# Kernel optimization log

Hardware: AMD Instinct MI355X
Metric: run time of the kernel (lower is better)

Reference implementation:

```python
import math
import jax
import jax.numpy as jnp
from jax import lax
import numpy as np

D_MODEL = 1024
BATCH = 2
SEQ = 8192
DEPTH = 1
DEC_BATCH = 32
DEC_SEQ = 4
PAST_LEN = 8192
PAGE_SIZE = 128

HEAD_DIM = 64
N_HEADS = D_MODEL // HEAD_DIM
H_MOBA = N_HEADS // 2
H_NSA = N_HEADS - H_MOBA
H_NSA_KV = 2
NSA_GROUP = H_NSA // H_NSA_KV
W_MOBA = H_MOBA * HEAD_DIM
W_NSA = H_NSA * HEAD_DIM
W_NSA_KV = H_NSA_KV * HEAD_DIM
D_IN = 4 * W_MOBA + 2 * W_NSA + 6 * W_NSA_KV + 3 * H_NSA
MOBA_BLOCK = 256
MOBA_TOPK = 3
CMP_LEN = 32
CMP_STRIDE = 16
CMP_HIDDEN = 2 * HEAD_DIM
SLC_BLOCK = 64
SLC_TOPN = 16
WINDOW = 512
N_BUCKETS = 32
MAX_DISTANCE = 128
Q_BLOCK = 64
RMS_EPS = 1e-6
NEG = -1e30
FORCE = 1e9
TINY = 1e-30


def proj_splits():
    sizes = [W_MOBA] * 4 + [W_NSA] + [W_NSA_KV] * 6 + [3 * H_NSA, W_NSA]
    return [int(s) for s in np.cumsum(sizes)[:-1]]


def rmsnorm(x, gain):
    xf = x.astype(jnp.float32)
    inv = lax.rsqrt(jnp.mean(xf * xf, axis=-1, keepdims=True) + RMS_EPS)
    return (xf * inv).astype(x.dtype) * gain


def masked_softmax(logits, mask):
    logits = jnp.where(mask, logits.astype(jnp.float32), NEG)
    p = jnp.exp(logits - jnp.max(logits, axis=-1, keepdims=True)) * mask
    return p / jnp.maximum(jnp.sum(p, axis=-1, keepdims=True), TINY)


def t5_bucket(rel):
    n = jnp.maximum(rel, 0)
    exact = N_BUCKETS // 2
    nf = jnp.maximum(n, 1).astype(jnp.float32)
    large = exact + (jnp.log(nf / exact) / math.log(MAX_DISTANCE / exact) * (N_BUCKETS - exact)).astype(jnp.int32)
    return jnp.where(n < exact, n, jnp.minimum(large, N_BUCKETS - 1))


def project(x, c, w_ada_l, b_ada_l, gain_l, w_in_l):
    B, T, _ = x.shape
    shift, scale, gate = jnp.split(c @ w_ada_l + b_ada_l, 3, axis=-1)
    h = rmsnorm(x, gain_l) * (1.0 + scale[:, None]) + shift[:, None]
    (q_m, k_m, v_m, z_m, q_n, kc, vc, ks, vs, kw, vw, g_n, z_n) = jnp.split(h @ w_in_l, proj_splits(), axis=-1)
    heads = lambda a: a.reshape(B, T, -1, HEAD_DIM)
    gates = jax.nn.sigmoid(g_n).reshape(B, T, H_NSA, 3)
    return (gate, z_m, z_n, heads(q_m), heads(k_m), heads(v_m), heads(q_n),
            heads(kc), heads(vc), heads(ks), heads(vs), heads(kw), heads(vw), gates)


def moba_keys(k, v):
    B, L, H, Dh = k.shape
    nb = -(-L // MOBA_BLOCK)
    pad = ((0, 0), (0, nb * MOBA_BLOCK - L), (0, 0), (0, 0))
    kb = jnp.pad(k, pad).reshape(B, nb, MOBA_BLOCK, H, Dh)
    vb = jnp.pad(v, pad).reshape(B, nb, MOBA_BLOCK, H, Dh)
    kmean = jnp.mean(kb.astype(jnp.float32), axis=2).astype(k.dtype)
    return kb, vb, kmean


def moba_attend(q, qpos, kb, vb, kmean, bias_tab):
    B, Q, H, Dh = q.shape
    nb = kb.shape[1]
    cur = qpos // MOBA_BLOCK
    s = jnp.einsum('bqhd,bnhd->bhqn', q, kmean).astype(jnp.float32)
    full = jnp.arange(nb, dtype=jnp.int32)[None, :] < cur[:, None]
    top = min(MOBA_TOPK, nb)
    _, idx = lax.top_k(jnp.where(full, s, NEG), top)
    own = jnp.broadcast_to(cur[None, None, :, None], (B, H, Q, 1))
    blocks = jnp.concatenate([idx, own], axis=-1)
    ok = jnp.concatenate([idx < cur[None, None, :, None], jnp.ones_like(own, dtype=bool)], axis=-1)
    bi = jnp.arange(B)[:, None, None, None]
    hi = jnp.arange(H)[None, :, None, None]
    kg = kb[bi, blocks, :, hi]
    vg = vb[bi, blocks, :, hi]
    n = (top + 1) * MOBA_BLOCK
    logits = jnp.einsum('bqhd,bhqnkd->bhqnk', q, kg) * (HEAD_DIM ** -0.5)
    rel = qpos[None, None, :, None, None] - (blocks[..., None] * MOBA_BLOCK + jnp.arange(MOBA_BLOCK, dtype=jnp.int32))
    mask = ok[..., None] & (rel >= 0)
    hh = jnp.arange(H)[None, :, None, None, None]
    logits = logits.astype(jnp.float32) + bias_tab[hh, t5_bucket(rel)].astype(jnp.float32)
    p = masked_softmax(logits.reshape(B, H, Q, n), mask.reshape(B, H, Q, n))
    o = jnp.einsum('bhqn,bhqnd->bqhd', p.astype(vg.dtype), vg.reshape(B, H, Q, n, Dh))
    return o.reshape(B, Q, H * Dh)


def nsa_compress(rows, pe, w1, w2):
    B, L, Hk, Dh = rows.shape
    n_cmp = (L - CMP_LEN) // CMP_STRIDE + 1
    idx = jnp.arange(n_cmp)[:, None] * CMP_STRIDE + jnp.arange(CMP_LEN)[None, :]
    blk = rows[:, idx] + pe[:, None, :]
    blk = jnp.moveaxis(blk, 3, 2).reshape(B, n_cmp, Hk, CMP_LEN * Dh)
    return jax.nn.silu(blk @ w1) @ w2


def nsa_keys(kc_r, vc_r, ks_r, vs_r, pe, kw1, kw2, vw1, vw2):
    B, L, Hk, Dh = ks_r.shape
    kc = nsa_compress(kc_r, pe[0], kw1, kw2)
    vc = nsa_compress(vc_r, pe[1], vw1, vw2)
    n_cmp = kc.shape[1]
    start = jnp.arange(n_cmp, dtype=jnp.int32) * CMP_STRIDE
    cmp_end = start + (CMP_LEN - 1)
    n_slc = -(-L // SLC_BLOCK)
    bstart = jnp.arange(n_slc, dtype=jnp.int32) * SLC_BLOCK
    ov = ((start[:, None] < bstart[None, :] + SLC_BLOCK) & (cmp_end[:, None] >= bstart[None, :])).astype(jnp.float32)
    pad = ((0, 0), (0, n_slc * SLC_BLOCK - L), (0, 0), (0, 0))
    ksb = jnp.pad(ks_r, pad).reshape(B, n_slc, SLC_BLOCK, Hk, Dh)
    vsb = jnp.pad(vs_r, pad).reshape(B, n_slc, SLC_BLOCK, Hk, Dh)
    return kc, vc, cmp_end, ov, ksb, vsb


def nsa_attend(q, gates, qpos, kc, vc, cmp_end, ov, ksb, vsb, kw, vw, kw_pos, bias_tab):
    B, Q = q.shape[:2]
    G = NSA_GROUP
    sc = HEAD_DIM ** -0.5
    qg = q.reshape(B, Q, H_NSA_KV, G, HEAD_DIM)
    bt = bias_tab.reshape(H_NSA_KV, G, N_BUCKETS)
    lc = jnp.einsum('bqkgd,bnkd->bkgqn', qg, kc) * sc
    pc = masked_softmax(lc, (cmp_end[None, :] <= qpos[:, None])[None, None, None])
    o_cmp = jnp.einsum('bkgqn,bnkd->bqkgd', pc.astype(vc.dtype), vc)
    n_slc = ov.shape[1]
    imp = jnp.einsum('bkgqn,ns->bkqs', pc, ov)
    cur = qpos // SLC_BLOCK
    j = jnp.arange(n_slc, dtype=jnp.int32)[None, :]
    avail = j <= cur[:, None]
    forced = (j == 0) | (j == cur[:, None]) | (j == cur[:, None] - 1)
    imp = jnp.where(avail, jnp.where(forced, FORCE, imp), NEG)
    top = min(SLC_TOPN, n_slc)
    _, idx = lax.top_k(imp, top)
    bi = jnp.arange(B)[:, None, None, None]
    ki = jnp.arange(H_NSA_KV)[None, :, None, None]
    ks = ksb[bi, idx, :, ki]
    vs = vsb[bi, idx, :, ki]
    ls = jnp.einsum('bqkgd,bkqnsd->bkgqns', qg, ks) * sc
    rel_s = qpos[None, None, :, None, None] - (idx[..., None] * SLC_BLOCK + jnp.arange(SLC_BLOCK, dtype=jnp.int32))
    mask_s = (idx <= cur[None, None, :, None])[..., None] & (rel_s >= 0)
    kk = jnp.arange(H_NSA_KV)[None, :, None, None, None, None]
    gg = jnp.arange(G)[None, None, :, None, None, None]
    ls = ls.astype(jnp.float32) + bt[kk, gg, t5_bucket(rel_s)[:, :, None]].astype(jnp.float32)
    n = top * SLC_BLOCK
    ps = masked_softmax(ls.reshape(B, H_NSA_KV, G, Q, n), mask_s.reshape(B, H_NSA_KV, 1, Q, n))
    o_slc = jnp.einsum('bkgqn,bkqnd->bqkgd', ps.astype(vs.dtype), vs.reshape(B, H_NSA_KV, Q, n, HEAD_DIM))
    lw = jnp.einsum('bqkgd,bwkd->bkgqw', qg, kw) * sc
    rel_w = qpos[:, None] - kw_pos[None, :]
    mask_w = (rel_w >= 0) & (rel_w < WINDOW) & (kw_pos[None, :] >= 0)
    lw = lw.astype(jnp.float32) + bt[:, :, t5_bucket(rel_w)].astype(jnp.float32)
    pw = masked_softmax(lw, mask_w)
    o_win = jnp.einsum('bkgqw,bwkd->bqkgd', pw.astype(vw.dtype), vw)
    g = gates.reshape(B, Q, H_NSA_KV, G, 3)
    o = g[..., 0:1] * o_cmp + g[..., 1:2] * o_slc + g[..., 2:3] * o_win
    return o.reshape(B, Q, W_NSA)


def mix_out(x, gate, o_m, z_m, o_n, z_n, w_out_l):
    mixed = jnp.concatenate([o_m * jax.nn.silu(z_m), o_n * jax.nn.silu(z_n)], axis=-1)
    return x + gate[:, None, :] * (mixed @ w_out_l)


def prompt_layer(x, c, lp, bias_m, bias_n):
    w_ada_l, b_ada_l, gain_l, w_in_l, pe, kw1, kw2, vw1, vw2, w_out_l = lp
    B, T, _ = x.shape
    (gate, z_m, z_n, q_m, k_m, v_m, q_n, kc_r, vc_r, ks_r, vs_r, kw_r, vw_r, gates) = project(x, c, w_ada_l, b_ada_l, gain_l, w_in_l)
    kb, vb, kmean = moba_keys(k_m, v_m)
    nk = nsa_keys(kc_r, vc_r, ks_r, vs_r, pe, kw1, kw2, vw1, vw2)
    wpad = ((0, 0), (WINDOW, 0), (0, 0), (0, 0))
    kw_pad = jnp.pad(kw_r, wpad)
    vw_pad = jnp.pad(vw_r, wpad)
    nc = T // Q_BLOCK
    chunk = lambda a: jnp.moveaxis(a.reshape(B, nc, Q_BLOCK, *a.shape[2:]), 1, 0)
    pos = jnp.arange(T, dtype=jnp.int32).reshape(nc, Q_BLOCK)

    def step(args):
        qm, qn, g, p = args
        s0 = p[0]
        kw = lax.dynamic_slice_in_dim(kw_pad, s0, WINDOW + Q_BLOCK, axis=1)
        vw = lax.dynamic_slice_in_dim(vw_pad, s0, WINDOW + Q_BLOCK, axis=1)
        kw_pos = s0 - WINDOW + jnp.arange(WINDOW + Q_BLOCK, dtype=jnp.int32)
        o_m = moba_attend(qm, p, kb, vb, kmean, bias_m)
        o_n = nsa_attend(qn, g, p, *nk, kw, vw, kw_pos, bias_n)
        return o_m, o_n

    o_m, o_n = lax.map(step, (chunk(q_m), chunk(q_n), chunk(gates), pos))
    unchunk = lambda o: jnp.moveaxis(o, 0, 1).reshape(B, T, -1)
    x_new = mix_out(x, gate, unchunk(o_m), z_m, unchunk(o_n), z_n, w_out_l)
    wb = min(WINDOW, T)
    return (x_new, jnp.stack([k_m, v_m], axis=2), jnp.stack([kc_r, vc_r, ks_r, vs_r], axis=2),
            jnp.stack([kw_r, vw_r], axis=2)[:, T - wb:])


def sample_layer(x, c, cache_m, cache_n, win_state, page_table, lp, bias_m, bias_n):
    w_ada_l, b_ada_l, gain_l, w_in_l, pe, kw1, kw2, vw1, vw2, w_out_l = lp
    B, S, _ = x.shape
    P = page_table.shape[1] * cache_m.shape[1]
    (gate, z_m, z_n, q_m, k_m, v_m, q_n, kc_r, vc_r, ks_r, vs_r, kw_r, vw_r, gates) = project(x, c, w_ada_l, b_ada_l, gain_l, w_in_l)
    past_m = cache_m[page_table].reshape(B, P, 2, H_MOBA, HEAD_DIM)
    past_n = cache_n[page_table].reshape(B, P, 4, H_NSA_KV, HEAD_DIM)
    cat = lambda past, new: jnp.concatenate([past, new], axis=1)
    qpos = P + jnp.arange(S, dtype=jnp.int32)
# ... rest of the reference not shown
```

## Files before the change

### kernel.hip

```cpp
#include <hip/hip_runtime.h>
#include <stdint.h>
#include <stdio.h>

#ifndef MEGA
#define MEGA 1
#endif
#ifndef REP
#define REP -1
#endif

#define DI __device__ __forceinline__
#define LAS __attribute__((address_space(3)))

typedef __attribute__((ext_vector_type(8))) short bf16x8;
typedef __attribute__((ext_vector_type(4))) short s16x4;
typedef __attribute__((ext_vector_type(16))) float f32x16;
typedef __attribute__((ext_vector_type(4))) float f32x4;
typedef __attribute__((ext_vector_type(8))) float f32x8;
typedef __attribute__((ext_vector_type(8))) __bf16 bf8v;
typedef __attribute__((ext_vector_type(4))) __bf16 bf4v;
typedef unsigned short u16;

constexpr int NP = 16384, NS = 128, NT = NP + NS;
constexpr int DINP = 3968;
constexpr float LOG2E = 1.4426950408889634f;
constexpr size_t O_YP = 0, O_YS = 16777216, O_MKP = 16908288, O_MKS = 33685504, O_NKP = 33816576,
                 O_NKS = 42205184, O_WP = 42270720, O_WS = 42532864;
constexpr size_t al256(size_t x) { return (x + 255) & ~(size_t)255; }
constexpr size_t WS_BAR = 0;
constexpr size_t WS_CTR = 16384;
constexpr size_t WS_ZERO_BYTES = 32768;
constexpr size_t WS_MOD = 32768;
constexpr size_t WS_WTIN = al256(WS_MOD + (size_t)34 * 3072 * 4);
constexpr size_t WS_WTOUT = al256(WS_WTIN + (size_t)DINP * 1024 * 2);
constexpr size_t WS_WC1K = al256(WS_WTOUT + (size_t)1024 * 1024 * 2);
constexpr size_t WS_WC1V = al256(WS_WC1K + (size_t)128 * 2048 * 2);
constexpr size_t WS_WC2K = al256(WS_WC1V + (size_t)128 * 2048 * 2);
constexpr size_t WS_WC2V = al256(WS_WC2K + (size_t)64 * 128 * 2);
constexpr size_t WS_KMP = al256(WS_WC2V + (size_t)64 * 128 * 2);
constexpr size_t WS_KMS = al256(WS_KMP + (size_t)2 * 32 * 4 * 512 * 4);
constexpr size_t WS_H = al256(WS_KMS + (size_t)32 * 32 * 512 * 4);
constexpr size_t WS_QM = al256(WS_H + (size_t)NT * 1024 * 2);
constexpr size_t WS_ZM = al256(WS_QM + (size_t)NT * 512 * 2);
constexpr size_t WS_QN = al256(WS_ZM + (size_t)NT * 512 * 2);
constexpr size_t WS_ZN = al256(WS_QN + (size_t)NT * 512 * 2);
constexpr size_t WS_GATES = al256(WS_ZN + (size_t)NT * 512 * 2);
constexpr size_t WS_KMB = al256(WS_GATES + (size_t)NT * 24 * 4);
constexpr size_t WS_VMB = al256(WS_KMB + (size_t)2 * 8 * 8192 * 64 * 2);
constexpr size_t WS_KSB = al256(WS_VMB + (size_t)2 * 8 * 8192 * 64 * 2);
constexpr size_t WS_VSB = al256(WS_KSB + (size_t)2 * 2 * 8192 * 64 * 2);
constexpr size_t WS_KWB = al256(WS_VSB + (size_t)2 * 2 * 8192 * 64 * 2);
constexpr size_t WS_VWB = al256(WS_KWB + (size_t)2 * 2 * 8192 * 64 * 2);
constexpr size_t WS_CKB = al256(WS_VWB + (size_t)2 * 2 * 8192 * 64 * 2);
constexpr size_t WS_CVB = al256(WS_CKB + (size_t)34 * 2 * 512 * 64 * 2);
constexpr size_t WS_MIXED = al256(WS_CVB + (size_t)34 * 2 * 512 * 64 * 2);
constexpr size_t WS_XNEW = al256(WS_MIXED + (size_t)NT * 1024 * 2);
constexpr size_t WS_SEL = al256(WS_XNEW + (size_t)NT * 1024 * 4);
constexpr size_t WS_LIST = al256(WS_SEL + (size_t)2 * 8 * 8192 * 4);
constexpr size_t WS_PART = al256(WS_LIST + (size_t)2 * 8 * 32 * 8192 * 2);
constexpr size_t WS_END0 = al256(WS_PART + (size_t)2 * 8 * 8192 * 3 * 68 * 4);
constexpr size_t WS_LUTG = WS_END0;
constexpr size_t WS_END = al256(WS_LUTG + (size_t)16 * 2 * 768 * 4);
constexpr size_t WS_MCNT = WS_CTR + 4096;

constexpr int LDS_BYTES = 66560;
constexpr int NTHREADS = 256;

struct Params {
    const float *x_p, *x_s, *c_p, *c_s, *cache_m, *cache_n, *win_state;
    const int* page_table;
    const float *w_ada, *b_ada, *norm_gain, *w_in, *cmp_pe, *k_w1, *k_w2, *v_w1, *v_w2, *w_out, *rel_bias, *final_gain;
    float* out;
    unsigned char* ws;
};

DI bf16x8 cvt8(f32x4 a, f32x4 b) {
    f32x8 v = {a.x, a.y, a.z, a.w, b.x, b.y, b.z, b.w};
    return __builtin_bit_cast(bf16x8, __builtin_convertvector(v, bf8v));
}
DI uint2 cvt4(float a, float b, float c, float d) {
    f32x4 v = {a, b, c, d};
    return __builtin_bit_cast(uint2, __builtin_convertvector(v, bf4v));
}
DI u16 cvt1(float a) { __bf16 h = (__bf16)a; return __builtin_bit_cast(u16, h); }
DI float bf2f(u16 u) { return __uint_as_float((unsigned)u << 16); }
DI float fexp2(float x) { return __builtin_amdgcn_exp2f(x); }
DI float silu_f(float z) { return z / (1.f + __expf(-z)); }
DI float sigmoid_f(float z) { return 1.f / (1.f + __expf(-z)); }
DI int crow(int i, int h) { return (i & 3) + 8 * (i >> 2) + 4 * h; }
DI f32x16 mfma32(bf16x8 a, bf16x8 b, f32x16 c) { return __builtin_amdgcn_mfma_f32_32x32x16_bf16(a, b, c, 0, 0, 0); }
DI float wave_sum(float v) {
#pragma unroll
    for (int o = 1; o < 64; o <<= 1) v += __shfl_xor(v, o);
    return v;
}
DI int opaque(int v) { asm volatile("" : "+v"(v)); return v; }
DI int opaque_s(int v) { asm volatile("" : "+s"(v)); return v; }
DI f32x16 zero16() { f32x16 z; for (int i = 0; i < 16; ++i) z[i] = 0.f; return z; }
DI s16x4 tr_read(const char* p) {
    return __builtin_amdgcn_ds_read_tr16_b64_v4i16((LAS s16x4*)(LAS char*)p);
}

#define XB_TMO      128
#define XB_XCNT(j)  (256  + 64 * (j))
#define XB_XSUB(j)  (1280 + 64 * (j))
#define XB_XGEN(j)  (2304 + 64 * (j))
#define XB_TOP      3328
#define XB_TOPGEN   3392
#define XCD_BAR_WORDS 3456
#define XB_SPIN_CAP (1u << 22)

DI unsigned xb_ld(unsigned* p)              { return __hip_atomic_load(p, __ATOMIC_RELAXED, __HIP_MEMORY_SCOPE_AGENT); }
DI unsigned xb_add(unsigned* p, unsigned v) { return __hip_atomic_fetch_add(p, v, __ATOMIC_RELAXED, __HIP_MEMORY_SCOPE_AGENT); }
DI unsigned xb_xcc_id() { return (unsigned)__builtin_amdgcn_s_getreg((3 << 11) | 20) & 0xFu; }
#define XB_SPIN(cond, bar) do { unsigned _sp = 0; while (cond) { __builtin_amdgcn_s_sleep(1); \
    if ((++_sp & 255u) == 0u) { if (xb_ld(&(bar)[XB_TMO])) break; if (_sp > XB_SPIN_CAP) { atomicAdd(&(bar)[XB_TMO], 1u); break; } } } } while (0)

struct XcdBarrier { unsigned* bar; unsigned x; volatile LAS unsigned* st; };

DI XcdBarrier xcd_barrier_post(unsigned* bar, volatile LAS unsigned* st) {
    XcdBarrier b; b.bar = bar; b.x = xb_xcc_id(); b.st = st;
    if (threadIdx.x == 0) (void)xb_add(&bar[XB_XCNT(b.x)], 1u);
    return b;
}
DI void xcd_barrier_complete(unsigned* bar, unsigned x, unsigned& nloc, unsigned& nx) {
    const unsigned G = gridDim.x * gridDim.y * gridDim.z;
    unsigned sum, cnt, mine, sp = 0u;
    for (;;) {
        sum = 0u; cnt = 0u; mine = 0u;
#pragma unroll
        for (unsigned j = 0; j < 16; ++j) { const unsigned c = xb_ld(&bar[XB_XCNT(j)]); sum += c; cnt += (c > 0u) ? 1u : 0u; mine = (j == x) ? c : mine; }
        if (sum == G) break;
        __builtin_amdgcn_s_sleep(1);
        if ((++sp & 255u) == 0u) { if (xb_ld(&bar[XB_TMO])) break; if (sp > XB_SPIN_CAP) { atomicAdd(&bar[XB_TMO], 1u); break; } }
    }
    nloc = mine > 0u ? mine : 1u; nx = cnt > 0u ? cnt : 1u;
}
DI void xcd_barrier(const XcdBarrier& b) {
    asm volatile("s_waitcnt vmcnt(0)" ::: "memory");
    __syncthreads();
    if (threadIdx.x == 0) {
        unsigned* bar = b.bar;
        __builtin_amdgcn_s_waitcnt(0);
        unsigned nloc = b.st[0], nx = b.st[1];
        if (nloc == 0u) { xcd_barrier_complete(bar, b.x, nloc, nx); b.st[0] = nloc; b.st[1] = nx; }
        const unsigned old = xb_add(&bar[XB_XSUB(b.x)], 1u);
        const unsigned gen = old / nloc;
        if (old + 1u == (gen + 1u) * nloc) {
            __builtin_amdgcn_fence(__ATOMIC_RELEASE, "agent");
            asm volatile("s_waitcnt vmcnt(0)" ::: "memory");
            const unsigned og = xb_add(&bar[XB_TOP], 1u);
            const unsigned tg = og / nx;
            if (og + 1u == (tg + 1u) * nx) xb_add(&bar[XB_TOPGEN], 1u);
            else XB_SPIN(xb_ld(&bar[XB_TOPGEN]) == tg, bar);
            __builtin_amdgcn_fence(__ATOMIC_ACQUIRE, "agent");
            xb_add(&bar[XB_XGEN(b.x)], 1u);
            asm volatile("s_waitcnt vmcnt(0)" ::: "memory");
        } else {
            XB_SPIN(xb_ld(&bar[XB_XGEN(b.x)]) == gen, bar);
            __builtin_amdgcn_fence(__ATOMIC_ACQUIRE, "agent");
            asm volatile("s_waitcnt vmcnt(0)" ::: "memory");
        }
    }
    __syncthreads();
}

DI int t5_bucket(int n) {
    if (n < 16) return n;
    int b = 16;
    b += n >= 19; b += n >= 21; b += n >= 24; b += n >= 27; b += n >= 31; b += n >= 35; b += n >= 40; b += n >= 46;
    b += n >= 52; b += n >= 59; b += n >= 67; b += n >= 77; b += n >= 87; b += n >= 99; b += n >= 113;
    return b;
}

constexpr int LW = 768;
DI int perm_in(int n) { return n < 3328 ? n : (n < 3352 ? 3840 + (n - 3328) : n - 24); }

DI void transpose_item(const float* __restrict__ W, int K, int N, u16* __restrict__ WT, int kt, int nt, bool perm, char* sm) {
    float* scr = (float*)sm;
    const int t = opaque(threadIdx.x);
    const int k0 = kt * 64, n0 = nt * 64;
#pragma unroll 4
    for (int i = 0; i < 16; ++i) {
        const int kk = (t >> 6) + 4 * i, n = n0 + (t & 63);
        scr[kk * 65 + (t & 63)] = (n < N) ? W[(size_t)(k0 + kk) * N + n] : 0.f;
    }
    __syncthreads();
    const int nl = t >> 2, kc = (t & 3) * 16, nn = n0 + nl;
    if (nn < N) {
        const int np = perm ? perm_in(nn) : nn;
        float v[16];
#pragma unroll
        for (int j = 0; j < 16; ++j) v[j] = scr[(kc + j) * 65 + nl];
        f32x4 a = {v[0], v[1], v[2], v[3]}, b = {v[4], v[5], v[6], v[7]}, c = {v[8], v[9], v[10], v[11]}, d = {v[12], v[13], v[14], v[15]};
        bf16x8* dst = (bf16x8*)(WT + (size_t)np * K + k0 + kc);
        dst[0] = cvt8(a, b); dst[1] = cvt8(c, d);
    }
    __syncthreads();
}

DI void kmean_item(const float* __restrict__ base, const int* __restrict__ pt, int b, int n, float* __restrict__ outp, char* sm) {
    float* scr = (float*)sm;
    const int t = opaque(threadIdx.x), lane = t & 63, w = t >> 6;
    f32x4 a0 = {0.f, 0.f, 0.f, 0.f}, a1 = {0.f, 0.f, 0.f, 0.f};
#pragma unroll
    for (int hf = 0; hf < 2; ++hf) {
        const int pos0 = n * 256 + hf * 128;
        const size_t r0 = pt ? (size_t)pt[b * 64 + (pos0 >> 7)] * 128 : (size_t)b * 8192 + pos0;
        const float* rp = base + (r0 + w) * 1024 + lane * 4;
#pragma unroll 4
        for (int rr = 0; rr < 32; ++rr) {
            a0 += __builtin_nontemporal_load((const f32x4*)(rp + (size_t)rr * 4096));
            a1 += __builtin_nontemporal_load((const f32x4*)(rp + (size_t)rr * 4096 + 256));
        }
    }
    *(f32x4*)(scr + w * 512 + lane * 4) = a0;
// ... 199 lines not shown
        for (int i = 0; i < 4; ++i) rb[i] = *(const bf16x8*)(bp + (size_t)(32 * i) * ldb + kt * 64);
    };
    auto loadBn = [&](bf16x8 (&rb)[4], int kt) {
#pragma unroll
        for (int i = 0; i < 4; ++i) rb[i] = *(const bf16x8*)(bpn + (size_t)(32 * i) * ldb + kt * 64);
    };
    auto store = [&](const typename AL::Raw& RA, const bf16x8 (&rb)[4], int kt, char* dA) {
        bf16x8 ra[4];
        al.cvt(RA, ra, AL::kmap(kt));
#pragma unroll
        for (int i = 0; i < 4; ++i) {
            const int row = lrow + 32 * i;
            const int off = row * 128 + ((lch ^ ((row >> 1) & 7)) << 4);
            *(bf16x8*)(dA + off) = ra[i];
            *(bf16x8*)(dA + 16384 + off) = rb[i];
        }
    };
    auto compute = [&](const char* cA) {
        const char* cB = cA + 16384;
        bf16x8 a[2][2], b[2][2];
        auto rd = [&](int set, int ks) {
#pragma unroll
            for (int mi = 0; mi < 2; ++mi) { const int row = wm * 64 + mi * 32 + r; a[set][mi] = *(const bf16x8*)(cA + row * 128 + (((2 * ks + h) ^ ((row >> 1) & 7)) << 4)); }
#pragma unroll
            for (int ni = 0; ni < 2; ++ni) { const int row = wn * 64 + ni * 32 + r; b[set][ni] = *(const bf16x8*)(cB + row * 128 + (((2 * ks + h) ^ ((row >> 1) & 7)) << 4)); }
        };
        auto mm = [&](int set) {
#pragma unroll
            for (int mi = 0; mi < 2; ++mi)
#pragma unroll
                for (int ni = 0; ni < 2; ++ni) acc[mi][ni] = mfma32(a[set][mi], b[set][ni], acc[mi][ni]);
        };
        rd(0, 0); rd(1, 1);
        __builtin_amdgcn_sched_barrier(0);
        mm(0); rd(0, 2);
        __builtin_amdgcn_sched_barrier(0);
        mm(1); rd(1, 3);
        __builtin_amdgcn_sched_barrier(0);
        mm(0); mm(1);
    };
    char* buf0 = sm; char* buf1 = sm + 32768;
    if (!pre) {
        al.load(RA0, AL::kmap(0)); loadB(RB0, AL::kmap(0));
        al.load(RA1, AL::kmap(1)); loadB(RB1, AL::kmap(1));
    }
    store(RA0, RB0, 0, buf0);
    __syncthreads();
    if (2 < nk) { al.load(RA0, AL::kmap(2)); loadB(RB0, AL::kmap(2)); }
    for (int kt = 0; kt < nk; kt += 2) {
        compute(buf0);
        store(RA1, RB1, kt + 1, buf1);
        if (kt + 3 < nk) { al.load(RA1, AL::kmap(kt + 3)); loadB(RB1, AL::kmap(kt + 3)); }
        else if (has_next) { aln.load(RA1, AL::kmap(1)); loadBn(RB1, AL::kmap(1)); }
        __syncthreads();
        compute(buf1);
        if (kt + 2 < nk) {
            store(RA0, RB0, kt + 2, buf0);
            if (kt + 4 < nk) { al.load(RA0, AL::kmap(kt + 4)); loadB(RB0, AL::kmap(kt + 4)); }
            else if (has_next) { aln.load(RA0, AL::kmap(0)); loadBn(RB0, AL::kmap(0)); }
        }
        __syncthreads();
    }
}

template <int LD, int MODE>
DI void epi_store(const f32x16 (&acc)[2][2], float* fb, u16* bb) {
#pragma unroll
    for (int mi = 0; mi < 2; ++mi)
#pragma unroll
        for (int ni = 0; ni < 2; ++ni)
#pragma unroll
            for (int i = 0; i < 16; ++i) {
                const int off = (mi * 32 + (i & 3) + 8 * (i >> 2)) * LD + ni * 32;
                const float v = acc[mi][ni][i];
                if (MODE == 0) fb[off] = v;
                else if (MODE == 1) bb[off] = cvt1(v);
                else bb[off] = cvt1(silu_f(v));
            }
}

DI void gemm1_tile(const Params& p, GemmRegs<ALoadBf16>& G, bool pre, int tm, int tn, bool has_next, int tmn, int tnn, char* sm) {
    f32x16 acc[2][2];
#pragma unroll
    for (int a = 0; a < 2; ++a)
#pragma unroll
        for (int b = 0; b < 2; ++b) acc[a][b] = zero16();
    ALoadBf16 al{(const u16*)(p.ws + WS_H), 1024, tm * 128};
    ALoadBf16 aln{(const u16*)(p.ws + WS_H), 1024, tmn * 128};
    gemm_mainloop(acc, G, pre, al, (const u16*)(p.ws + WS_WTIN), 1024, tn * 128, 16, sm, has_next, aln, tnn * 128);
    const int t_ = opaque(threadIdx.x), lane = t_ & 63, w = t_ >> 6, wm = w >> 1, wn = w & 1, r = lane & 31, h = lane >> 5;
    const bool smp = tm == 128;
    const size_t rloc = (size_t)(smp ? 0 : tm * 128) + wm * 64 + 4 * h;
    const size_t rall = (size_t)tm * 128 + wm * 64 + 4 * h;
    const int cl = wn * 64 + r;
    if (tn < 4) epi_store<512, 1>(acc, nullptr, (u16*)(p.ws + WS_QM) + rall * 512 + tn * 128 + cl);
    else if (tn < 12) {
        epi_store<1024, 0>(acc, p.out + (smp ? O_MKS : O_MKP) + rloc * 1024 + (tn - 4) * 128 + cl, nullptr);
        if (!smp) {
            u16* dst = (u16*)(p.ws + (tn < 8 ? WS_KMB : WS_VMB)) + (((size_t)(tm >> 6) * 8 + 2 * (tn & 3) + wn) * 8192 + (tm & 63) * 128 + wm * 64 + 4 * h) * 64 + r;
            epi_store<64, 1>(acc, nullptr, dst);
            if (tn < 8) {
                float* kp = (float*)(p.ws + WS_KMP) + ((((size_t)(tm >> 6) * 32 + ((tm & 63) >> 1)) * 4 + (tm & 1) * 2 + wm) * 512) + (tn - 4) * 128 + cl;
#pragma unroll
                for (int ni = 0; ni < 2; ++ni) {
                    float cs = 0.f;
#pragma unroll
                    for (int mi = 0; mi < 2; ++mi)
#pragma unroll
                        for (int i = 0; i < 16; ++i) cs += acc[mi][ni][i];
                    cs += __shfl_xor(cs, 32);
                    if (h == 0) kp[ni * 32] = cs;
                }
            }
        }
    }
    else if (tn < 16) epi_store<512, 2>(acc, nullptr, (u16*)(p.ws + WS_ZM) + rall * 512 + (tn - 12) * 128 + cl);
    else if (tn < 20) epi_store<512, 1>(acc, nullptr, (u16*)(p.ws + WS_QN) + rall * 512 + (tn - 16) * 128 + cl);
    else if (tn < 24) {
        epi_store<512, 0>(acc, p.out + (smp ? O_NKS : O_NKP) + rloc * 512 + (tn - 20) * 128 + cl, nullptr);
        if (!smp && tn >= 22) {
            u16* dst = (u16*)(p.ws + (tn == 22 ? WS_KSB : WS_VSB)) + (((size_t)(tm >> 6) * 2 + wn) * 8192 + (tm & 63) * 128 + wm * 64 + 4 * h) * 64 + r;
            epi_store<64, 1>(acc, nullptr, dst);
        }
    }
    else if (tn < 26) {
        const int coff = (tn - 24) * 128 + cl;
        if (smp) {
            float* fb = p.out + O_WS + ((size_t)(wm * 16 + h) * 512 + 508) * 256 + coff;
#pragma unroll
            for (int mi = 0; mi < 2; ++mi)
#pragma unroll
                for (int ni = 0; ni < 2; ++ni)
#pragma unroll
                    for (int i = 0; i < 16; ++i) fb[((mi * 8 + 2 * (i >> 2)) * 512 + (i & 3)) * 256 + ni * 32] = acc[mi][ni][i];
        } else {
            u16* dst = (u16*)(p.ws + (tn == 24 ? WS_KWB : WS_VWB)) + (((size_t)(tm >> 6) * 2 + wn) * 8192 + (tm & 63) * 128 + wm * 64 + 4 * h) * 64 + r;
            epi_store<64, 1>(acc, nullptr, dst);
            if ((tm & 63) >= 60)
                epi_store<256, 0>(acc, p.out + O_WP + ((size_t)(tm >> 6) * 512 + ((tm & 63) - 60) * 128 + wm * 64 + 4 * h) * 256 + coff, nullptr);
        }
    }
    else if (tn < 30) epi_store<512, 2>(acc, nullptr, (u16*)(p.ws + WS_ZN) + rall * 512 + (tn - 26) * 128 + cl);
    else {
        if (wn == 0 && r < 24) {
            float* gb = (float*)(p.ws + WS_GATES) + rall * 24 + r;
#pragma unroll
            for (int mi = 0; mi < 2; ++mi)
#pragma unroll
                for (int i = 0; i < 16; ++i) gb[(mi * 32 + (i & 3) + 8 * (i >> 2)) * 24] = sigmoid_f(acc[mi][0][i]);
        }
    }
}

DI void gemm2_tile(const Params& p, GemmRegs<ALoadBf16>& G, bool pre, int tm, int tn, bool has_next, int tmn, int tnn, char* sm) {
    f32x16 acc[2][2];
#pragma unroll
    for (int a = 0; a < 2; ++a)
#pragma unroll
        for (int b = 0; b < 2; ++b) acc[a][b] = zero16();
    ALoadBf16 al{(const u16*)(p.ws + WS_MIXED), 1024, tm * 128};
    ALoadBf16 aln{(const u16*)(p.ws + WS_MIXED), 1024, tmn * 128};
    gemm_mainloop(acc, G, pre, al, (const u16*)(p.ws + WS_WTOUT), 1024, tn * 128, 16, sm, has_next, aln, tnn * 128);
    const int t_ = opaque(threadIdx.x), lane = t_ & 63, w = t_ >> 6, wm = w >> 1, wn = w & 1, r = lane & 31, h = lane >> 5;
    const bool smp = tm == 128;
    const float* mod = (const float*)(p.ws + WS_MOD);
    const int col = tn * 128 + wn * 64 + r;
    const size_t rloc = (size_t)(smp ? 0 : tm * 128) + wm * 64 + 4 * h;
    const float* xb = (smp ? p.x_s : p.x_p) + rloc * 1024 + col;
    float* ob = (float*)(p.ws + WS_XNEW) + ((size_t)tm * 128 + wm * 64 + 4 * h) * 1024 + col;
    const float* gb = mod + (size_t)(smp ? 2 + wm * 16 + h : (tm >> 6)) * 3072 + 2048 + col;
#pragma unroll
    for (int mi = 0; mi < 2; ++mi)
#pragma unroll
        for (int ni = 0; ni < 2; ++ni) {
            float xv[16], gv[16];
#pragma unroll
            for (int i = 0; i < 16; ++i) {
                const int off = (mi * 32 + (i & 3) + 8 * (i >> 2)) * 1024 + ni * 32;
                xv[i] = __builtin_nontemporal_load(xb + off);
                gv[i] = smp ? gb[(mi * 8 + 2 * (i >> 2)) * 3072 + ni * 32] : gb[ni * 32];
            }
#pragma unroll
            for (int i = 0; i < 16; ++i) {
                const int off = (mi * 32 + (i & 3) + 8 * (i >> 2)) * 1024 + ni * 32;
                ob[off] = xv[i] + gv[i] * acc[mi][ni][i];
            }
        }
}

DI void compress_item(const Params& p, bool dec, int kv, int b, int it8, char* sm) {
    f32x16 acc[2][2];
#pragma unroll
    for (int a = 0; a < 2; ++a)
#pragma unroll
        for (int c = 0; c < 2; ++c) acc[a][c] = zero16();
    ALoadCmp al;
    al.init(dec ? p.cache_n : p.out + O_NKP, dec ? p.page_table : nullptr, b, it8 * 64, kv, p.cmp_pe + kv * 2048);
    GemmRegs<ALoadCmp> G;
    gemm_mainloop(acc, G, false, al, (const u16*)(p.ws + (kv ? WS_WC1V : WS_WC1K)), 2048, 0, 32, sm, false, al, 0);
    const int t_ = opaque(threadIdx.x), lane = t_ & 63, w = t_ >> 6, wm = w >> 1, wn = w & 1, r = lane & 31, h = lane >> 5;
#pragma unroll
    for (int mi = 0; mi < 2; ++mi)
#pragma unroll
        for (int ni = 0; ni < 2; ++ni) {
            const int col = wn * 64 + ni * 32 + r;
#pragma unroll
            for (int i = 0; i < 16; ++i) {
                const int row = wm * 64 + mi * 32 + crow(i, h);
                *(u16*)(sm + row * 256 + ((((col >> 3) ^ (row & 15))) << 4) + (col & 7) * 2) = cvt1(silu_f(acc[mi][ni][i]));
            }
        }
    __syncthreads();
    f32x16 o2[2] = {zero16(), zero16()};
    const u16* w2t = (const u16*)(p.ws + (kv ? WS_WC2V : WS_WC2K));
    const int arow = 32 * w + r;
#pragma unroll
    for (int ks = 0; ks < 8; ++ks) {
        const bf16x8 a = *(const bf16x8*)(sm + arow * 256 + (((2 * ks + h) ^ (arow & 15)) << 4));
#pragma unroll
        for (int ni = 0; ni < 2; ++ni) {
            const bf16x8 bb = *(const bf16x8*)(w2t + (size_t)(ni * 32 + r) * 128 + 16 * ks + 8 * h);
            o2[ni] = mfma32(a, bb, o2[ni]);
        }
    }
    u16* cmp = (u16*)(p.ws + (kv ? WS_CVB : WS_CKB)) + ((size_t)((dec ? 2 + b : b) * 2 + (w >> 1)) * 512) * 64;
#pragma unroll
    for (int ni = 0; ni < 2; ++ni)
#pragma unroll
        for (int i = 0; i < 16; ++i) {
            const int blk = it8 * 64 + 32 * (w & 1) + crow(i, h);
            if (blk <= 510) cmp[(size_t)blk * 64 + ni * 32 + r] = cvt1(o2[ni][i]);
        }
    __syncthreads();
}

struct Flash { f32x16 o0, o1; float m, l; };
DI void flash_init(Flash& st) { st.o0 = zero16(); st.o1 = zero16(); st.m = -1e20f; st.l = 0.f; }

struct TileRegs { f32x4 k[4], v[4]; };
DI void tile_issue(TileRegs& R, const TileSrc& s, int pos0) {
    const int t = threadIdx.x;
    const float* rp = ts_row(s, pos0 + (t >> 2));
    const f32x4* kp = (const f32x4*)(rp + s.kcol + (t & 3) * 16);
    const f32x4* vp = (const f32x4*)(rp + s.vcol + (t & 3) * 16);
#pragma unroll
    for (int j = 0; j < 4; ++j) { R.k[j] = kp[j]; R.v[j] = vp[j]; }
}
DI void tile_store(const TileRegs& R, char* kbuf, char* vbuf) {
    const int t = threadIdx.x, key = t >> 2, q4 = t & 3, sw = (key >> 1) & 7;
    *(bf16x8*)(kbuf + key * 128 + (((2 * q4) ^ sw) << 4)) = cvt8(R.k[0], R.k[1]);
    *(bf16x8*)(kbuf + key * 128 + (((2 * q4 + 1) ^ sw) << 4)) = cvt8(R.k[2], R.k[3]);
    *(bf16x8*)(vbuf + key * 128 + (2 * q4) * 16) = cvt8(R.v[0], R.v[1]);
    *(bf16x8*)(vbuf + key * 128 + (2 * q4 + 1) * 16) = cvt8(R.v[2], R.v[3]);
}

constexpr int IMPLD = 132;

template <int MASK, bool NEAR, int PASS>
DI void flash_tile(Flash& st, const bf16x8 (&qf)[4], const char* kbuf, const char* vbuf, int pos0, int qpos, bool on,
                   const float* lut, float bfar, float* imp_row, float rinv) {
    const int lane = threadIdx.x & 63, r = lane & 31, h = lane >> 5;
    f32x16 s[2] = {zero16(), zero16()};
#pragma unroll
    for (int ks = 0; ks < 4; ++ks) {
        const int ka = r * 128 + (((2 * ks + h) ^ ((r >> 1) & 7)) << 4);
        const bf16x8 a0 = *(const bf16x8*)(kbuf + ka);
        const bf16x8 a1 = *(const bf16x8*)(kbuf + 4096 + ka);
        s[0] = mfma32(a0, qf[ks], s[0]);
        s[1] = mfma32(a1, qf[ks], s[1]);
    }
    constexpr float c1 = 0.125f * LOG2E;
    float alpha = 1.f;
    float rs = 0.f;
    if (!NEAR) {
        const float bc = MASK == 2 ? 0.f : bfar;
        float mref;
        if (PASS != 2) {
            float mr = s[0][0];
#pragma unroll
            for (int i = 1; i < 16; ++i) mr = fmaxf(mr, s[0][i]);
#pragma unroll
            for (int i = 0; i < 16; ++i) mr = fmaxf(mr, s[1][i]);
            float mx = on ? mr * c1 + bc : -1e30f;
            mx = fmaxf(mx, __shfl_xor(mx, 32));
            const float mnew = fmaxf(st.m, mx);
            alpha = fexp2(st.m - mnew);
            st.m = mnew;
            mref = mnew;
        } else mref = st.m;
        float bm = on ? bc - mref : -1e30f;
        if (PASS == 2) bm = on ? bm + __log2f(rinv) : -1e30f;
#pragma unroll
        for (int tt = 0; tt < 2; ++tt)
#pragma unroll
            for (int i = 0; i < 16; ++i) { const float pv = fexp2(s[tt][i] * c1 + bm); s[tt][i] = pv; rs += pv; }
    } else {
        float mx = -1e30f;
        if (MASK == 2) {
            const int dq = opaque(((qpos - 31) >> 4) - pos0 - 4 * h);
            const int oni = on ? 1 : 0;
#pragma unroll
            for (int tt = 0; tt < 2; ++tt)
#pragma unroll
                for (int i = 0; i < 16; ++i) {
                    const int rel = dq - (32 * tt + (i & 3) + 8 * (i >> 2));
                    float x = s[tt][i] * c1;
                    x = ((int)(rel >= 0) & oni) ? x : -1e30f;
                    s[tt][i] = x;
                    mx = fmaxf(mx, x);
                }
        } else {
            int dq = qpos - pos0 - 4 * h;
            dq = dq > 639 ? 639 : dq; dq = dq < -65 ? -65 : dq;
            dq = on ? dq : -65;
            const float* lp = lut + opaque(dq);
#pragma unroll
            for (int tt = 0; tt < 2; ++tt)
#pragma unroll
                for (int i = 0; i < 16; ++i) {
// ... 599 lines not shown
            for (int pos0 = lo; pos0 <= q0 + nq - 1; pos0 += 64) list[n++] = pos0;
            list[159] = n;
        }
        __syncthreads();
        const int ntile = list[159];
        Flash st; flash_init(st);
        const OnFn onf{0, qvalid, 0ull, 0ull, 0};
        if (dec) {
            TileSrc src;
            src.base = p.win_state; src.pt = nullptr; src.base_new = p.out + O_WS + (size_t)508 * 256;
            src.P = 512; src.ld = 256; src.newbs = 512; src.posoff = 7680; src.maxsrc = 515;
            src.kcol = kvh * 64; src.vcol = 128 + kvh * 64; src.b = b;
            run_tiles<1, 0>(st, qf, src, list, ntile, sm + SM_KV, qpos, qmin_w, qmax_w, onf, lut, bfar, nullptr, 0.f);
        } else {
            const size_t hb = (size_t)(b * 2 + kvh) * 8192 * 64;
            const BSrc bs{(const u16*)(p.ws + WS_KWB) + hb, (const u16*)(p.ws + WS_VWB) + hb, 8191};
            run_tiles_b<1, 0>(st, qf, bs, list, ntile, sm + SM_KV, qpos, qmin_w, qmax_w, onf, lut, bfar, nullptr, 0.f);
        }
        const float rl = g2 / fmaxf(st.l, 1e-30f);
        if (qvalid) {
            const u16* zrow = (const u16*)(p.ws + WS_ZN) + row * 512 + head * 64;
            u16* mrow = (u16*)(p.ws + WS_MIXED) + row * 1024 + 512 + head * 64;
#pragma unroll
            for (int a = 0; a < 4; ++a) {
                const int d0 = 8 * a + 4 * h;
                const f32x4 v0 = *(const f32x4*)(trow + 8 * a), v1 = *(const f32x4*)(trow + 32 + 8 * a);
                const uint2 z0 = *(const uint2*)(zrow + d0), z1 = *(const uint2*)(zrow + 32 + d0);
                *(uint2*)(mrow + d0) = cvt4((v0.x + rl * st.o0[4 * a]) * bf2f(z0.x & 0xffff), (v0.y + rl * st.o0[4 * a + 1]) * bf2f(z0.x >> 16),
                                            (v0.z + rl * st.o0[4 * a + 2]) * bf2f(z0.y & 0xffff), (v0.w + rl * st.o0[4 * a + 3]) * bf2f(z0.y >> 16));
                *(uint2*)(mrow + 32 + d0) = cvt4((v1.x + rl * st.o1[4 * a]) * bf2f(z1.x & 0xffff), (v1.y + rl * st.o1[4 * a + 1]) * bf2f(z1.x >> 16),
                                                 (v1.z + rl * st.o1[4 * a + 2]) * bf2f(z1.y & 0xffff), (v1.w + rl * st.o1[4 * a + 3]) * bf2f(z1.y >> 16));
            }
        }
    }
    __syncthreads();
}

constexpr int P2_CMP = 512, P2_G1 = 129 * 31;
DI void phase2(const Params& p, char* sm, int mode = 0) {
    if (mode != 2)
        for (int it = blockIdx.x; it < P2_CMP; it += gridDim.x) compress_item(p, true, it >> 8, (it >> 3) & 31, it & 7, sm);
    if (mode != 1) {
        const int x = blockIdx.x & 7, ntn = x < 7 ? 4 : 3, nb = gridDim.x >> 3, j = blockIdx.x >> 3;
        const int lim = 128 * ntn, nown = j < lim ? (lim - j + nb - 1) / nb : 0;
        auto tile_at = [&](int idx, int& tm, int& tn) -> bool {
            if (idx < nown) { const int s2 = j + idx * nb; tm = s2 / ntn; tn = 4 * x + s2 % ntn; return true; }
            const int e = j + (idx - nown) * nb;
            tm = 128; tn = e;
            return x == 7 && e < 31;
        };
        GemmRegs<ALoadBf16> G; bool pre = false;
        int tm = 0, tn = 0;
        bool have = tile_at(0, tm, tn);
        for (int idx = 0; have; ++idx) {
            int tmn = 0, tnn = 0;
            const bool hn = tile_at(idx + 1, tmn, tnn);
            gemm1_tile(p, G, pre, tm, tn, hn, tmn, tnn, sm);
            pre = hn; have = hn; tm = tmn; tn = tnn;
        }
    }
}
DI void phase3b(const Params& p, char* sm) {
    for (int it = blockIdx.x; it < 1024; it += gridDim.x) moba_sel_item(p, sm, (it >> 3) & 1, it & 7, 63 - (it >> 4));
}
constexpr int P4_CMPP = 32, P4_NSAS = 64, P4_MOBAS = 256, P4_NSAP = 1024, P4_PRE = 192;
constexpr int SM_PFX = 63744;
constexpr size_t WS_FLAG = WS_CTR + 12288;
DI void phase4(const Params& p, char* sm, int cidx = 0) {
    unsigned* ctr = (unsigned*)(p.ws + WS_CTR) + cidx * 64;
    unsigned* flag = (unsigned*)(p.ws + WS_FLAG);
    int* slot = (int*)(sm + LDS_BYTES - 16);
    int* pfx = (int*)(sm + SM_PFX);
    const unsigned* mcnt = (const unsigned*)(p.ws + WS_MCNT);
    for (int it = blockIdx.x; it < P4_CMPP; it += gridDim.x) {
        compress_item(p, false, it >> 4, (it >> 3) & 1, it & 7, sm);
        asm volatile("s_waitcnt vmcnt(0)" ::: "memory");
        __syncthreads();
        if (threadIdx.x == 0) {
            __builtin_amdgcn_fence(__ATOMIC_RELEASE, "agent");
            asm volatile("s_waitcnt vmcnt(0)" ::: "memory");
            (void)xb_add(&flag[64 * ((it >> 3) & 1)], 1u);
        }
    }
    for (int i = threadIdx.x; i < 512; i += NTHREADS) pfx[i] = i < 496 ? (int)((mcnt[i + (i / 31) + 0] + 127u) >> 7) : 0;
    __syncthreads();
    if (threadIdx.x < 64) {
        const int l = threadIdx.x;
        int c[8], tot = 0;
#pragma unroll
        for (int j = 0; j < 8; ++j) { c[j] = pfx[8 * l + j]; tot += c[j]; }
        int inc = tot;
#pragma unroll
        for (int o = 1; o < 64; o <<= 1) { const int y = __shfl_up(inc, o); if (l >= o) inc += y; }
        int base = inc - tot;
#pragma unroll
        for (int j = 0; j < 8; ++j) { if (8 * l + j < 496) pfx[8 * l + j] = base; base += c[j]; }
        if (l == 63) pfx[496] = inc;
    }
    __syncthreads();
    const int G = pfx[496];
    const int pre = G < P4_PRE ? G : P4_PRE;
    const int Gr = G - pre;
    const int nint = Gr < P4_NSAP ? Gr : P4_NSAP;
    const int total = P4_NSAS + P4_MOBAS + P4_NSAP + G;
    int seen = 0;
    for (;;) {
        if (threadIdx.x == 0) *slot = (int)__hip_atomic_fetch_add(ctr, 1u, __ATOMIC_RELAXED, __HIP_MEMORY_SCOPE_AGENT);
        __syncthreads();
        const int it = *slot;
        __syncthreads();
        if (it >= total) break;
        int r = it;
        if (r < P4_NSAS) { nsa_item(p, sm, true, r >> 1, r & 1, 0); continue; }
        r -= P4_NSAS;
        if (r < P4_MOBAS) { moba_item(p, sm, true, r >> 3, r & 7, 0); continue; }
        r -= P4_MOBAS;
        int kn = -1, kg = -1;
        if (r < pre) kg = r;
        else {
            r -= pre;
            if (r < 2 * nint) { if (r & 1) kg = pre + (r >> 1); else kn = r >> 1; }
            else if (Gr > P4_NSAP) kg = pre + r - nint; else kn = r - nint;
        }
        if (kn >= 0) {
            const int b = (kn >> 1) & 1;
            if (!((seen >> b) & 1)) {
                if (threadIdx.x == 0) {
                    unsigned sp = 0u;
                    while (xb_ld(&flag[64 * b]) < 16u) { __builtin_amdgcn_s_sleep(2); if (++sp > XB_SPIN_CAP) break; }
                    __builtin_amdgcn_fence(__ATOMIC_ACQUIRE, "agent");
                    asm volatile("s_waitcnt vmcnt(0)" ::: "memory");
                }
                __syncthreads();
                seen |= 1 << b;
            }
            nsa_item(p, sm, false, b, kn & 1, 255 - (kn >> 2));
            continue;
        }
        int lo = 0, hi = 496;
        while (hi - lo > 1) { const int mid = (lo + hi) >> 1; if (pfx[mid] <= kg) lo = mid; else hi = mid; }
        const int bh = lo / 31, n = lo - bh * 31;
        moba_gather_item(p, sm, bh >> 3, bh & 7, n, kg - pfx[lo], (int)mcnt[bh * 32 + n]);
    }
}
DI void phase4c(const Params& p, char* sm, int cidx = 0) {
    unsigned* ctr = (unsigned*)(p.ws + WS_CTR) + 128 + cidx * 64;
    int* slot = (int*)(sm + LDS_BYTES - 16);
    for (;;) {
        if (threadIdx.x == 0) *slot = (int)__hip_atomic_fetch_add(ctr, 1u, __ATOMIC_RELAXED, __HIP_MEMORY_SCOPE_AGENT);
        __syncthreads();
        const int it = *slot;
        __syncthreads();
        if (it >= 1024 + 8) break;
        if (it < 8) { GemmRegs<ALoadBf16> G; gemm2_tile(p, G, false, opaque_s(128), it, false, 0, 0, sm); continue; }
        const int r = it - 8;
        moba_own_item(p, sm, (r >> 3) & 1, r & 7, 63 - (r >> 4));
    }
}
DI void phase5(const Params& p, char* sm) {
    const int x = blockIdx.x & 7, nb = gridDim.x >> 3;
    GemmRegs<ALoadBf16> G; bool pre = false;
    for (int s2 = blockIdx.x >> 3; s2 < 128; s2 += nb) {
        const int s2n = s2 + nb; const bool hn = s2n < 128;
        gemm2_tile(p, G, pre, s2, x, hn, s2n, x, sm);
        pre = hn;
    }
}
DI void phase6(const Params& p, char* sm) {
    const int tt_ = opaque(threadIdx.x), lane = tt_ & 63, w = tt_ >> 6;
    const float* xnew = (const float*)(p.ws + WS_XNEW);
    for (int row = blockIdx.x * 4 + w; row < NT; row += gridDim.x * 4) {
        const float* xr = xnew + (size_t)row * 1024;
        float* yr = row < NP ? p.out + O_YP + (size_t)row * 1024 : p.out + O_YS + (size_t)(row - NP) * 1024;
        f32x4 v[4]; float ss = 0.f;
#pragma unroll
        for (int j = 0; j < 4; ++j) { v[j] = *(const f32x4*)(xr + lane * 4 + 256 * j); ss += v[j].x * v[j].x + v[j].y * v[j].y + v[j].z * v[j].z + v[j].w * v[j].w; }
        ss = wave_sum(ss);
        const float inv = rsqrtf(ss * (1.f / 1024.f) + 1e-6f);
#pragma unroll
        for (int j = 0; j < 4; ++j) {
            const f32x4 g = *(const f32x4*)(p.final_gain + lane * 4 + 256 * j);
            f32x4 o; o.x = v[j].x * inv * g.x; o.y = v[j].y * inv * g.y; o.z = v[j].z * inv * g.z; o.w = v[j].w * inv * g.w;
            *(f32x4*)(yr + lane * 4 + 256 * j) = o;
        }
    }
}

template <int PH>
__global__ void __launch_bounds__(NTHREADS, 2) phase_kernel(Params p) {
    extern __shared__ __attribute__((aligned(16))) char sm[];
    if (PH == 0) phase0(p, sm);
    else if (PH == 1) phase1(p, sm);
    else if (PH == 2) phase2(p, sm);
    else if (PH == 4) phase4(p, sm);
    else if (PH == 5) phase5(p, sm);
    else phase6(p, sm);
}

__global__ void __launch_bounds__(NTHREADS, 2) mega_kernel(Params p) {
    extern __shared__ __attribute__((aligned(16))) char sm[];
    uint4* xbw = (uint4*)(sm + LDS_BYTES - 32);
    if (threadIdx.x == 0) *xbw = make_uint4(0u, 0u, 0u, 0u);
    __syncthreads();
    XcdBarrier bar = xcd_barrier_post((unsigned*)(p.ws + WS_BAR), (volatile LAS unsigned*)(LAS char*)(sm + LDS_BYTES - 32));
    phase0(p, sm); xcd_barrier(bar);
    if (REP == 0) { phase0(p, sm); xcd_barrier(bar); }
    if (REP >= 1000 && REP < 1016) { phase0(p, sm, REP - 1000); xcd_barrier(bar); }
    phase1(p, sm); xcd_barrier(bar);
    if (REP == 1) { phase1(p, sm); xcd_barrier(bar); }
    phase2(p, sm); xcd_barrier(bar);
    if (REP == 2) { phase2(p, sm); xcd_barrier(bar); }
    if (REP == 20) { phase2(p, sm, 1); xcd_barrier(bar); }
    if (REP == 21) { phase2(p, sm, 2); xcd_barrier(bar); }
    phase3b(p, sm); xcd_barrier(bar);
    phase4(p, sm); xcd_barrier(bar);
    if (REP == 4) { phase4(p, sm, 1); xcd_barrier(bar); }
    phase4c(p, sm); xcd_barrier(bar);
    if (REP == 7) { phase4c(p, sm, 1); xcd_barrier(bar); }
    phase5(p, sm); xcd_barrier(bar);
    if (REP == 5) { phase5(p, sm); xcd_barrier(bar); }
    phase6(p, sm);
    if (REP == 6) { xcd_barrier(bar); phase6(p, sm); }
}

extern "C" void kernel_launch(void* const* d_in, const int* in_sizes, int n_in, void* d_out, int out_size, void* d_ws, size_t ws_size,
                              hipStream_t stream) {
    static int grid = 0;
    if (grid == 0) {
        if (n_in != 20 || ws_size < WS_END) { fprintf(stderr, "kernel_launch: unexpected n_in %d / ws %zu\n", n_in, ws_size); grid = -1; return; }
        int dev = 0, cus = 0, per_cu = 0;
        hipGetDevice(&dev);
        hipDeviceGetAttribute(&cus, hipDeviceAttributeMultiprocessorCount, dev);
#if MEGA
        hipFuncSetAttribute((const void*)mega_kernel, hipFuncAttributeMaxDynamicSharedMemorySize, LDS_BYTES);
        hipOccupancyMaxActiveBlocksPerMultiprocessor(&per_cu, (const void*)mega_kernel, NTHREADS, LDS_BYTES);
#else
        per_cu = 2;
#endif
        if (per_cu < 1) { fprintf(stderr, "kernel_launch: occupancy query %d\n", per_cu); per_cu = 1; }
        grid = cus * (per_cu < 2 ? per_cu : 2);
    }
    if (grid < 0) return;
    Params p{};
    p.x_p = (const float*)d_in[0]; p.x_s = (const float*)d_in[1]; p.c_p = (const float*)d_in[2]; p.c_s = (const float*)d_in[3];
    p.cache_m = (const float*)d_in[4]; p.cache_n = (const float*)d_in[5]; p.win_state = (const float*)d_in[6];
    p.page_table = (const int*)d_in[7];
    p.w_ada = (const float*)d_in[8]; p.b_ada = (const float*)d_in[9]; p.norm_gain = (const float*)d_in[10]; p.w_in = (const float*)d_in[11];
    p.cmp_pe = (const float*)d_in[12]; p.k_w1 = (const float*)d_in[13]; p.k_w2 = (const float*)d_in[14]; p.v_w1 = (const float*)d_in[15];
    p.v_w2 = (const float*)d_in[16]; p.w_out = (const float*)d_in[17]; p.rel_bias = (const float*)d_in[18]; p.final_gain = (const float*)d_in[19];
    p.out = (float*)d_out; p.ws = (unsigned char*)d_ws;
    hipMemsetAsync(d_ws, 0, WS_ZERO_BYTES, stream);
#if MEGA
    hipLaunchKernelGGL(mega_kernel, dim3(grid), dim3(NTHREADS), LDS_BYTES, stream, p);
#else
    hipLaunchKernelGGL(phase_kernel<0>, dim3(grid), dim3(NTHREADS), LDS_BYTES, stream, p);
    hipLaunchKernelGGL(phase_kernel<1>, dim3(grid), dim3(NTHREADS), LDS_BYTES, stream, p);
    hipLaunchKernelGGL(phase_kernel<2>, dim3(grid), dim3(NTHREADS), LDS_BYTES, stream, p);
    hipLaunchKernelGGL(phase_kernel<3>, dim3(grid), dim3(NTHREADS), LDS_BYTES, stream, p);
    hipLaunchKernelGGL(phase_kernel<4>, dim3(grid), dim3(NTHREADS), LDS_BYTES, stream, p);
    hipLaunchKernelGGL(phase_kernel<5>, dim3(grid), dim3(NTHREADS), LDS_BYTES, stream, p);
    hipLaunchKernelGGL(phase_kernel<6>, dim3(grid), dim3(NTHREADS), LDS_BYTES, stream, p);
#endif
}
```

Measured before the change: 1.089 ms.

## Fuse final RMSNorm into prompt output-projection epilogue via cross-tile row-sum exchange

The prompt-side output projection epilogue now applies the gated residual, computes per-row partial sums of squares, and exchanges them across the 8 column tiles of each row block through a workspace stats buffer and a spin counter. Each tile then applies the final RMSNorm and writes y_prompt directly. This removes the fp32 XNEW round trip and the grid barrier before phase6, which now only normalizes the sample rows. In exchange, blocks spin-wait on their peer tiles, which assumes all 8 tiles of a row block are co-resident, and the per-row reduction adds DPP shuffles and LDS traffic.

```diff
diff --git a/kernel.hip b/kernel.hip
--- a/kernel.hip
+++ b/kernel.hip
@@ -60,8 +60,10 @@
 constexpr size_t WS_PART = al256(WS_LIST + (size_t)2 * 8 * 32 * 8192 * 2);
 constexpr size_t WS_END0 = al256(WS_PART + (size_t)2 * 8 * 8192 * 3 * 68 * 4);
 constexpr size_t WS_LUTG = WS_END0;
-constexpr size_t WS_END = al256(WS_LUTG + (size_t)16 * 2 * 768 * 4);
+constexpr size_t WS_STAT = al256(WS_LUTG + (size_t)16 * 2 * 768 * 4);
+constexpr size_t WS_END = al256(WS_STAT + (size_t)128 * 8 * 128 * 4);
 constexpr size_t WS_MCNT = WS_CTR + 4096;
+constexpr size_t WS_PCNT = WS_CTR + 8192;
 
 constexpr int LDS_BYTES = 66560;
 constexpr int NTHREADS = 256;
@@ -567,6 +569,15 @@
     }
 }
 
+template <int CTRL> DI float dpp_mov(float v) {
+    return __builtin_bit_cast(float, __builtin_amdgcn_update_dpp(0, __builtin_bit_cast(int, v), CTRL, 0xF, 0xF, true));
+}
+DI float row16_sum(float v) {
+    v += dpp_mov<0xB1>(v); v += dpp_mov<0x4E>(v); v += dpp_mov<0x141>(v); v += dpp_mov<0x140>(v);
+    return v;
+}
+
+template <bool SMP>
 DI void gemm2_tile(const Params& p, GemmRegs<ALoadBf16>& G, bool pre, int tm, int tn, bool has_next, int tmn, int tnn, char* sm) {
     f32x16 acc[2][2];
 #pragma unroll
@@ -577,9 +588,69 @@
     ALoadBf16 aln{(const u16*)(p.ws + WS_MIXED), 1024, tmn * 128};
     gemm_mainloop(acc, G, pre, al, (const u16*)(p.ws + WS_WTOUT), 1024, tn * 128, 16, sm, has_next, aln, tnn * 128);
     const int t_ = opaque(threadIdx.x), lane = t_ & 63, w = t_ >> 6, wm = w >> 1, wn = w & 1, r = lane & 31, h = lane >> 5;
-    const bool smp = tm == 128;
     const float* mod = (const float*)(p.ws + WS_MOD);
     const int col = tn * 128 + wn * 64 + r;
+    if (!SMP) {
+        const size_t row0 = (size_t)tm * 128 + wm * 64 + 4 * h;
+        const float* xb = p.x_p + row0 * 1024 + col;
+        const float* gb = mod + (size_t)(tm >> 6) * 3072 + 2048 + col;
+        float* srow = (float*)(sm + 32768);
+#pragma unroll
+        for (int mi = 0; mi < 2; ++mi)
+#pragma unroll
+            for (int ni = 0; ni < 2; ++ni) {
+                float xv[16];
+                const float gv = gb[ni * 32];
+#pragma unroll
+                for (int i = 0; i < 16; ++i) xv[i] = __builtin_nontemporal_load(xb + (mi * 32 + (i & 3) + 8 * (i >> 2)) * 1024 + ni * 32);
+#pragma unroll
+                for (int i = 0; i < 16; ++i) acc[mi][ni][i] = xv[i] + gv * acc[mi][ni][i];
+            }
+#pragma unroll
+        for (int mi = 0; mi < 2; ++mi)
+#pragma unroll
+            for (int i = 0; i < 16; ++i) {
+                float ss = acc[mi][0][i] * acc[mi][0][i] + acc[mi][1][i] * acc[mi][1][i];
+                ss = row16_sum(ss);
+                ss += __shfl_xor(ss, 16);
+                if (r == 0) srow[wn * 128 + wm * 64 + mi * 32 + crow(i, h)] = ss;
+            }
+        __syncthreads();
+        unsigned* stats = (unsigned*)(p.ws + WS_STAT) + (size_t)tm * 1024;
+        unsigned* pc = (unsigned*)(p.ws + WS_PCNT) + tm * 8;
+        if (t_ < 128) {
+            __hip_atomic_store(stats + tn * 128 + t_, __float_as_uint(srow[t_] + srow[128 + t_]), __ATOMIC_RELAXED, __HIP_MEMORY_SCOPE_AGENT);
+            asm volatile("s_waitcnt vmcnt(0)" ::: "memory");
+            if (lane == 0) (void)xb_add(pc, 1u);
+        }
+        if (t_ == 0) {
+            unsigned sp = 0u;
+            while (xb_ld(pc) < 16u) { __builtin_amdgcn_s_sleep(1); if (++sp > XB_SPIN_CAP) break; }
+            __builtin_amdgcn_fence(__ATOMIC_ACQUIRE, "agent");
+            asm volatile("s_waitcnt vmcnt(0)" ::: "memory");
+        }
+        __syncthreads();
+        if (t_ < 128) {
+            float tot = 0.f;
+#pragma unroll
+            for (int q = 0; q < 8; ++q) tot += __uint_as_float(__hip_atomic_load(stats + q * 128 + t_, __ATOMIC_RELAXED, __HIP_MEMORY_SCOPE_AGENT));
+            srow[256 + t_] = rsqrtf(tot * (1.f / 1024.f) + 1e-6f);
+        }
+        __syncthreads();
+        const float fg0 = p.final_gain[col], fg1 = p.final_gain[col + 32];
+        float* yb = p.out + O_YP + row0 * 1024 + col;
+#pragma unroll
+        for (int mi = 0; mi < 2; ++mi)
+#pragma unroll
+            for (int i = 0; i < 16; ++i) {
+                const int ro = mi * 32 + (i & 3) + 8 * (i >> 2);
+                const float inv = srow[256 + wm * 64 + 4 * h + ro];
+                yb[ro * 1024] = acc[mi][0][i] * inv * fg0;
+                yb[ro * 1024 + 32] = acc[mi][1][i] * inv * fg1;
+            }
+        return;
+    }
+    const bool smp = true;
     const size_t rloc = (size_t)(smp ? 0 : tm * 128) + wm * 64 + 4 * h;
     const float* xb = (smp ? p.x_s : p.x_p) + rloc * 1024 + col;
     float* ob = (float*)(p.ws + WS_XNEW) + ((size_t)tm * 128 + wm * 64 + 4 * h) * 1024 + col;
@@ -1485,7 +1556,7 @@
         const int it = *slot;
         __syncthreads();
         if (it >= 1024 + 8) break;
-        if (it < 8) { GemmRegs<ALoadBf16> G; gemm2_tile(p, G, false, opaque_s(128), it, false, 0, 0, sm); continue; }
+        if (it < 8) { GemmRegs<ALoadBf16> G; gemm2_tile<true>(p, G, false, opaque_s(128), it, false, 0, 0, sm); continue; }
         const int r = it - 8;
         moba_own_item(p, sm, (r >> 3) & 1, r & 7, 63 - (r >> 4));
     }
@@ -1495,14 +1566,14 @@
     GemmRegs<ALoadBf16> G; bool pre = false;
     for (int s2 = blockIdx.x >> 3; s2 < 128; s2 += nb) {
         const int s2n = s2 + nb; const bool hn = s2n < 128;
-        gemm2_tile(p, G, pre, s2, x, hn, s2n, x, sm);
+        gemm2_tile<false>(p, G, pre, s2, x, hn, s2n, x, sm);
         pre = hn;
     }
 }
 DI void phase6(const Params& p, char* sm) {
     const int tt_ = opaque(threadIdx.x), lane = tt_ & 63, w = tt_ >> 6;
     const float* xnew = (const float*)(p.ws + WS_XNEW);
-    for (int row = blockIdx.x * 4 + w; row < NT; row += gridDim.x * 4) {
+    for (int row = NP + blockIdx.x * 4 + w; row < NT; row += gridDim.x * 4) {
         const float* xr = xnew + (size_t)row * 1024;
         float* yr = row < NP ? p.out + O_YP + (size_t)row * 1024 : p.out + O_YS + (size_t)(row - NP) * 1024;
         f32x4 v[4]; float ss = 0.f;
@@ -1550,10 +1621,8 @@
     if (REP == 4) { phase4(p, sm, 1); xcd_barrier(bar); }
     phase4c(p, sm); xcd_barrier(bar);
     if (REP == 7) { phase4c(p, sm, 1); xcd_barrier(bar); }
-    phase5(p, sm); xcd_barrier(bar);
-    if (REP == 5) { phase5(p, sm); xcd_barrier(bar); }
+    phase5(p, sm);
     phase6(p, sm);
-    if (REP == 6) { xcd_barrier(bar); phase6(p, sm); }
 }
 
 extern "C" void kernel_launch(void* const* d_in, const int* in_sizes, int n_in, void* d_out, int out_size, void* d_ws, size_t ws_size,
```

Result: faster. 1.066 ms (-2.2%).
